# Optimization experiments

Measured on AMD Instinct MI355X. Metric: run time of the kernel, lower is better.

Reference implementation:

```python
import math
import jax, jax.numpy as jnp
from jax import lax
import numpy as np

D_MODEL = 1024
BATCH = 32
SEQ = 256
DEPTH = 2
DEC_BATCH = 8
DEC_SEQ = 4096
PAST_LEN = 512

GRID_W = 64
N_BRANCH = 4
BRANCH_W = 256
CONV_W = 3
GQA_HEADS = 4
GQA_KV_HEADS = 2
GQA_GROUP = GQA_HEADS // GQA_KV_HEADS
GQA_HEAD_DIM = 64
RET_HEADS = 4
RET_KEY_DIM = 64
RET_VAL_DIM = 64
RET_CHUNK = 128
DIFF_HEADS = 4
DIFF_HEAD_DIM = 32
Q_BLOCK = 128
ROPE_THETA = 10000.0
EPS = 1e-6
GQA_Q_W = GQA_HEADS * GQA_HEAD_DIM
GQA_KV_W = GQA_KV_HEADS * GQA_HEAD_DIM
RET_QK_W = RET_HEADS * RET_KEY_DIM
RET_V_W = RET_HEADS * RET_VAL_DIM
DIFF_QK_W = DIFF_HEADS * 2 * DIFF_HEAD_DIM
DIFF_V_W = DIFF_HEADS * 2 * DIFF_HEAD_DIM
IN_WIDTHS = (
    BRANCH_W, BRANCH_W, BRANCH_W, BRANCH_W,
    GQA_Q_W, GQA_KV_W, GQA_KV_W, BRANCH_W,
    RET_QK_W, RET_QK_W, RET_V_W, BRANCH_W,
    DIFF_QK_W, DIFF_QK_W, DIFF_V_W, BRANCH_W,
)
IN_W = sum(IN_WIDTHS)


def split_points():
    return [int(s) for s in np.cumsum(IN_WIDTHS)[:-1]]


def rms_norm(x, gain=None):
    xf = x.astype(jnp.float32)
    y = xf * lax.rsqrt(jnp.mean(xf * xf, axis=-1, keepdims=True) + EPS)
    if gain is not None:
        y = y * gain.astype(jnp.float32)
    return y.astype(x.dtype)


def axial_rope_tables(n_tokens, head_dim):
    rows = n_tokens // GRID_W
    row = jnp.repeat(jnp.arange(rows, dtype=jnp.float32), GRID_W)
    col = jnp.tile(jnp.arange(GRID_W, dtype=jnp.float32), rows)
    n_axis = head_dim // 4
    inv_freq = ROPE_THETA ** (-jnp.arange(n_axis, dtype=jnp.float32) / n_axis)
    ang = jnp.concatenate([row[:, None] * inv_freq, col[:, None] * inv_freq], axis=-1)
    return jnp.cos(ang), jnp.sin(ang)


def apply_rope(x, cos, sin):
    half = x.shape[-1] // 2
    shape = (1, x.shape[1]) + (1,) * (x.ndim - 3) + (half,)
    cos = cos.reshape(shape).astype(x.dtype)
    sin = sin.reshape(shape).astype(x.dtype)
    x1, x2 = x[..., :half], x[..., half:]
    return jnp.concatenate([x1 * cos - x2 * sin, x1 * sin + x2 * cos], axis=-1)


def map_query_blocks(fn, q):
    B, T = q.shape[:2]
    nb = T // Q_BLOCK
    qb = jnp.moveaxis(q.reshape((B, nb, Q_BLOCK) + q.shape[2:]), 1, 0)
    out = lax.map(fn, qb)
    return jnp.moveaxis(out, 0, 1).reshape((B, T) + out.shape[3:])


def gqa_attention(q, k, v):
    scale = GQA_HEAD_DIM ** -0.5

    def block(qb):
        s = jnp.einsum("bqhgd,bshd->bhgqs", qb, k).astype(jnp.float32) * scale
        p = jax.nn.softmax(s, axis=-1).astype(v.dtype)
        return jnp.einsum("bhgqs,bshd->bqhgd", p, v)

    return map_query_blocks(block, q)


def diff_attention(q, k, v, lam):
    scale = DIFF_HEAD_DIM ** -0.5

    def block(qb):
        s = jnp.einsum("bqhcd,bshcd->bhcqs", qb, k).astype(jnp.float32) * scale
        p = jax.nn.softmax(s, axis=-1)
        a = (p[:, :, 0] - lam * p[:, :, 1]).astype(v.dtype)
        return jnp.einsum("bhqs,bshe->bqhe", a, v)

    return map_query_blocks(block, q)


def short_conv_mixer(b_gate, c_gate, u, conv_w):
    g = c_gate * u
    gp = jnp.pad(g, ((0, 0), (1, 1), (0, 0)))
    y = gp[:, :-2] * conv_w[0] + gp[:, 1:-1] * conv_w[1] + gp[:, 2:] * conv_w[2]
    return b_gate * y


def retention_chunkwise(q, k, v, log_gamma, s0):
    B, T, H, _ = q.shape
    dv = v.shape[-1]
    n_chunks = T // RET_CHUNK
    pos = jnp.arange(RET_CHUNK, dtype=jnp.float32)
    lg = log_gamma.astype(jnp.float32)
    rel = pos[:, None] - pos[None, :]
    decay_mask = jnp.where(rel >= 0, jnp.exp(lg[:, None, None] * jnp.maximum(rel, 0.0)), 0.0)
    q_decay = jnp.exp(lg[None, :] * (pos[:, None] + 1.0))
    k_decay = jnp.exp(lg[None, :] * (RET_CHUNK - 1.0 - pos[:, None]))
    chunk_decay = jnp.exp(lg * RET_CHUNK)

    def to_chunks(a):
        a = a.astype(jnp.float32)
        return jnp.moveaxis(a.reshape(B, n_chunks, RET_CHUNK, H, a.shape[-1]), 1, 0)

    def step(S, blk):
        qc, kc, vc = blk
        scores = jnp.einsum("bihd,bjhd->bhij", qc, kc) * decay_mask
        o = jnp.einsum("bhij,bjhe->bihe", scores, vc)
        o = o + jnp.einsum("bihd,bhde->bihe", qc, S) * q_decay[None, :, :, None]
        S = S * chunk_decay[None, :, None, None] + jnp.einsum(
            "bjhd,bjhe->bhde", kc * k_decay[None, :, :, None], vc)
        return S, o

    s_final, o = lax.scan(step, s0.astype(jnp.float32), (to_chunks(q), to_chunks(k), to_chunks(v)))
    o = jnp.moveaxis(o, 0, 1).reshape(B, T, H, dv)
    return o, s_final


def mixer_sublayer(h, p, lambda_init, rope_gqa, rope_diff, cached):
    latent = cached is not None
    B, T, _ = h.shape
    z = h @ p["w_in"]
    (a_bg, a_cg, a_in, a_gate, g_q, g_k, g_v, g_gate,
     r_q, r_k, r_v, r_gate, d_q, d_k, d_v, d_gate) = jnp.split(z, split_points(), axis=-1)

    y_a = short_conv_mixer(a_bg, a_cg, a_in, p["conv_w"])

    gq = rms_norm(g_q.reshape(B, T, GQA_KV_HEADS, GQA_GROUP, GQA_HEAD_DIM), p["gqa_q_gain"])
    gk = rms_norm(g_k.reshape(B, T, GQA_KV_HEADS, GQA_HEAD_DIM), p["gqa_k_gain"])
    gv = g_v.reshape(B, T, GQA_KV_HEADS, GQA_HEAD_DIM)
    if latent:
        gq = apply_rope(gq, *rope_gqa)
        gk_all = jnp.concatenate([cached[0].astype(gk.dtype), apply_rope(gk, *rope_gqa)], axis=1)
        gv_all = jnp.concatenate([cached[1].astype(gv.dtype), gv], axis=1)
    else:
        gk_all, gv_all = gk, gv
    y_b = gqa_attention(gq, gk_all, gv_all).reshape(B, T, GQA_Q_W)

    rq = r_q.reshape(B, T, RET_HEADS, RET_KEY_DIM)
    rk = r_k.reshape(B, T, RET_HEADS, RET_KEY_DIM) * (RET_KEY_DIM ** -0.5)
    rv = r_v.reshape(B, T, RET_HEADS, RET_VAL_DIM)
    log_g = jax.nn.log_sigmoid(p["ret_decay"].astype(jnp.float32))
    if latent:
        s_fwd, s_bwd = cached[4][:, 0], cached[4][:, 1]
    else:
        s_fwd = s_bwd = jnp.zeros((B, RET_HEADS, RET_KEY_DIM, RET_VAL_DIM), jnp.float32)
    o_f, sf_new = retention_chunkwise(rq, rk, rv, log_g[0], s_fwd)
    o_b, sb_new = retention_chunkwise(jnp.flip(rq, 1), jnp.flip(rk, 1), jnp.flip(rv, 1), log_g[1], s_bwd)
    o_r = (o_f + jnp.flip(o_b, 1)).astype(h.dtype)
    y_c = rms_norm(o_r).reshape(B, T, RET_V_W)

    dq = d_q.reshape(B, T, DIFF_HEADS, 2, DIFF_HEAD_DIM)
    dk = d_k.reshape(B, T, DIFF_HEADS, 2, DIFF_HEAD_DIM)
    dv = d_v.reshape(B, T, DIFF_HEADS, 2 * DIFF_HEAD_DIM)
    lam_p = p["diff_lambda"].astype(jnp.float32)
    lam = jnp.exp(jnp.sum(lam_p[0] * lam_p[1])) - jnp.exp(jnp.sum(lam_p[2] * lam_p[3])) + lambda_init
    if latent:
        dq = apply_rope(dq, *rope_diff)
        dk_all = jnp.concatenate([cached[2].astype(dk.dtype), apply_rope(dk, *rope_diff)], axis=1)
        dv_all = jnp.concatenate([cached[3].astype(dv.dtype), dv], axis=1)
    else:
        dk_all, dv_all = dk, dv
    o_d = diff_attention(dq, dk_all, dv_all, lam)
    y_d = (rms_norm(o_d, p["diff_norm_gain"]) * (1.0 - lambda_init)).reshape(B, T, DIFF_V_W)

    branches = (y_a * jax.nn.silu(a_gate), y_b * jax.nn.silu(g_gate),
                y_c * jax.nn.silu(r_gate), y_d * jax.nn.silu(d_gate))
    gates = jax.nn.sigmoid(h @ p["w_mgate"])
    merged = None
    for i, y in enumerate(branches):
        term = gates[..., i * D_MODEL:(i + 1) * D_MODEL] * (y @ p["w_branch"][i])
        merged = term if merged is None else merged + term
    out = merged @ p["w_out"]
    if latent:
        return out, None
    ret_state = jnp.stack([sf_new, sb_new], axis=1).astype(h.dtype)
    return out, (gk, gv, dk, dv, ret_state)


def adaln_params(cond, w_ada_l, b_ada_l):
    mod = jax.nn.silu(cond) @ w_ada_l + b_ada_l
    return jnp.split(mod, 3, axis=-1)


def setup_inputs(seed: int = 0) -> dict:
    key = jax.random.key(seed)
    ks = jax.random.split(key, 24)
    f32 = jnp.float32

    def nrm(k, shape, s):
        return s * jax.random.normal(k, shape, f32)

    ret_logit = jnp.log(2.0 ** (5.0 + jnp.arange(RET_HEADS, dtype=f32)) - 1.0)
    return {
        "x_prompt": nrm(ks[0], (BATCH, SEQ, D_MODEL), 1.0),
        "x_sample": nrm(ks[1], (DEC_BATCH, DEC_SEQ, D_MODEL), 1.0),
        "cache_gqa_k": nrm(ks[2], (DEC_BATCH, DEPTH, PAST_LEN, GQA_KV_HEADS, GQA_HEAD_DIM), 1.0),
        "cache_gqa_v": nrm(ks[3], (DEC_BATCH, DEPTH, PAST_LEN, GQA_KV_HEADS, GQA_HEAD_DIM), 1.0),
        "cache_diff_k": nrm(ks[4], (DEC_BATCH, DEPTH, PAST_LEN, DIFF_HEADS, 2, DIFF_HEAD_DIM), 1.0),
        "cache_diff_v": nrm(ks[5], (DEC_BATCH, DEPTH, PAST_LEN, DIFF_HEADS, 2 * DIFF_HEAD_DIM), 1.0),
        "state_ret": nrm(ks[6], (DEC_BATCH, DEPTH, 2, RET_HEADS, RET_KEY_DIM, RET_VAL_DIM), 0.5),
        "c": nrm(ks[7], (DEC_BATCH, D_MODEL), 1.0),
        "c_ctx": nrm(ks[8], (D_MODEL,), 1.0),
        "w_ada": nrm(ks[9], (DEPTH, D_MODEL, 3 * D_MODEL), 0.3 * D_MODEL ** -0.5),
        "b_ada": nrm(ks[10], (DEPTH, 3 * D_MODEL), 0.01),
        "norm_gain": 1.0 + nrm(ks[11], (DEPTH, D_MODEL), 0.05),
        "w_in": nrm(ks[12], (DEPTH, D_MODEL, IN_W), D_MODEL ** -0.5),
        "conv_w": nrm(ks[13], (DEPTH, CONV_W, BRANCH_W), CONV_W ** -0.5),
        "gqa_q_gain": 1.0 + nrm(ks[14], (DEPTH, GQA_HEAD_DIM), 0.05),
        "gqa_k_gain": 1.0 + nrm(ks[15], (DEPTH, GQA_HEAD_DIM), 0.05),
        "ret_decay": ret_logit + nrm(ks[16], (DEPTH, 2, RET_HEADS), 0.1),
        "diff_lambda": nrm(ks[17], (DEPTH, 4, DIFF_HEAD_DIM), 0.1),
        "diff_norm_gain": 1.0 + nrm(ks[18], (DEPTH, 2 * DIFF_HEAD_DIM), 0.05),
        "w_branch": nrm(ks[19], (DEPTH, N_BRANCH, BRANCH_W, D_MODEL), BRANCH_W ** -0.5),
        "w_mgate": nrm(ks[20], (DEPTH, D_MODEL, N_BRANCH * D_MODEL), D_MODEL ** -0.5),
        "w_out": nrm(ks[21], (DEPTH, D_MODEL, D_MODEL), D_MODEL ** -0.5),
        "final_gain": 1.0 + nrm(ks[22], (D_MODEL,), 0.05),
    }


def reference(x_prompt, x_sample, cache_gqa_k, cache_gqa_v, cache_diff_k, cache_diff_v, state_ret,
              c, c_ctx, w_ada, b_ada, norm_gain, w_in, conv_w, gqa_q_gain, gqa_k_gain, ret_decay,
              diff_lambda, diff_norm_gain, w_branch, w_mgate, w_out, final_gain):
    n_lat = x_sample.shape[1]
    rope_gqa = axial_rope_tables(n_lat, GQA_HEAD_DIM)
    rope_diff = axial_rope_tables(n_lat, DIFF_HEAD_DIM)
    xp, xs = x_prompt, x_sample
    ctx_lists = ([], [], [], [], [])
    for l in range(DEPTH):
# ... rest of the reference not shown
```

## Files before the change

### kernel.hip

```cpp
#include <hip/hip_runtime.h>
#include <hip/hip_bf16.h>
#include <hip/hip_cooperative_groups.h>
#include <cstdio>
namespace cg = cooperative_groups;

typedef unsigned short u16;
using bf16x8 = __attribute__((ext_vector_type(8))) short;
using f32x16 = __attribute__((ext_vector_type(16))) float;
using u32x4 = __attribute__((ext_vector_type(4))) unsigned;
using u32x2 = __attribute__((ext_vector_type(2))) unsigned;

#define DI __device__ __forceinline__
#define MFMA32(a, b, c) __builtin_amdgcn_mfma_f32_32x32x16_bf16((a), (b), (c), 0, 0, 0)

#ifndef REP_A1
#define REP_A1 1
#endif
#ifndef REP_B2
#define REP_B2 1
#endif
#ifndef PIPE_C
#define PIPE_C true
#endif
constexpr int DM = 1024;
constexpr int INW = 3840;
constexpr int MC = 8192;
constexpr int MT = 40960;
constexpr int NKL = 4608;
constexpr int LSTR = 72;
constexpr float EPSN = 1e-6f;
constexpr int SMEM_BYTES = 2 * 2 * 128 * LSTR * 2;

constexpr size_t OUT_GK = 41943040ull;
constexpr size_t OUT_GV = 44040192ull;
constexpr size_t OUT_DK = 46137344ull;
constexpr size_t OUT_DV = 50331648ull;
constexpr size_t OUT_ST = 54525952ull;

constexpr size_t OFF_WinT = 0ull;
constexpr size_t OFF_WgT = 15728640ull;
constexpr size_t OFF_WbT = 32505856ull;
constexpr size_t OFF_WoT = 36700160ull;
constexpr size_t OFF_mod = 40894464ull;
constexpr size_t OFF_rope = 41115648ull;
constexpr size_t OFF_H = 41123840ull;
constexpr size_t OFF_Z = 125009920ull;
constexpr size_t OFF_KG = 439582720ull;
constexpr size_t OFF_VtG = 449019904ull;
constexpr size_t OFF_KD = 458457088ull;
constexpr size_t OFF_VtD = 477331456ull;
constexpr size_t OFF_VtGc = 496205824ull;
constexpr size_t OFF_VtDc = 498302976ull;
constexpr size_t OFF_VtRc = 502497280ull;
constexpr size_t OFF_VtRl = 506691584ull;
constexpr size_t OFF_U = 523468800ull;
constexpr size_t OFF_SinT = 565411840ull;
constexpr size_t OFF_Y = 586383360ull;
constexpr size_t OFF_bar = 670269440ull;
constexpr size_t WS_NEED = 670283264ull;
struct Params {
  const float *x_prompt, *x_sample, *cache_gk, *cache_gv, *cache_dk, *cache_dv, *state_ret, *c, *c_ctx, *w_ada, *b_ada,
      *norm_gain, *w_in, *conv_w, *q_gain, *k_gain, *ret_decay, *diff_lambda, *diff_gain, *w_branch, *w_mgate, *w_out, *final_gain;
  float* out;
  unsigned char* ws;
};

typedef float f32x2 __attribute__((ext_vector_type(2)));
typedef __bf16 bf16x2_t __attribute__((ext_vector_type(2)));
typedef const Params __attribute__((address_space(4))) CPar;
DI CPar& PP() { CPar* q = (CPar*)__builtin_amdgcn_kernarg_segment_ptr(); asm volatile("" : "+s"(q)); return *q; }
DI unsigned pack2(float a, float b) {
  const f32x2 v = {a, b};
  return __builtin_bit_cast(unsigned, __builtin_convertvector(v, bf16x2_t));
}
DI u16 f2bf(float a) { return (u16)(pack2(a, 0.f) & 0xffffu); }
DI float bflo(unsigned v) { return __uint_as_float(v << 16); }
DI float bfhi(unsigned v) { return __uint_as_float(v & 0xffff0000u); }
DI float silu_f(float x) { return x / (1.f + __expf(-x)); }
DI float sigmoid_f(float x) { return 1.f / (1.f + __expf(-x)); }
DI f32x16 zero16() { f32x16 z; _Pragma("unroll") for (int i = 0; i < 16; ++i) z[i] = 0.f; return z; }
DI int otid() { int t = (int)__builtin_amdgcn_workitem_id_x(); asm volatile("" : "+v"(t)); return t; }
DI int vblock() { const int b = (int)blockIdx.x, g = (int)gridDim.x; return ((g & 7) == 0) ? (b & 7) * (g >> 3) + (b >> 3) : b; }
DI size_t tix(int r, int k, int ksl) { return ((size_t)((r >> 7) * ksl + (k >> 5)) << 12) + ((r & 127) << 5) + (k & 31); }
#define XB_TMO      128
#define XB_XCNT(j)  (256  + 64 * (j))
#define XB_XSUB(j)  (1280 + 64 * (j))
#define XB_XGEN(j)  (2304 + 64 * (j))
#define XB_TOP      3328
#define XB_TOPGEN   3392
#define XCD_BAR_WORDS 3456
#define XB_SPIN_CAP (1u << 18)
#define LAS __attribute__((address_space(3)))

__device__ __forceinline__ unsigned xb_ld(unsigned* p)              { return __hip_atomic_load(p, __ATOMIC_RELAXED, __HIP_MEMORY_SCOPE_AGENT); }
__device__ __forceinline__ unsigned xb_add(unsigned* p, unsigned v) { return __hip_atomic_fetch_add(p, v, __ATOMIC_RELAXED, __HIP_MEMORY_SCOPE_AGENT); }
__device__ __forceinline__ unsigned xb_xcc_id() { return (unsigned)__builtin_amdgcn_s_getreg((3 << 11) | 20) & 0xFu; }
#define XB_SPIN(cond, bar) do { unsigned _sp = 0; while (cond) { __builtin_amdgcn_s_sleep(1); \
    if ((++_sp & 255u) == 0u) { if (xb_ld(&(bar)[XB_TMO])) break; if (_sp > XB_SPIN_CAP) { atomicAdd(&(bar)[XB_TMO], 1u); break; } } } } while (0)

struct XcdBarrier {
    unsigned* bar; unsigned x;
    volatile LAS unsigned* st;
};

__device__ __forceinline__ XcdBarrier xcd_barrier_post(unsigned* bar, volatile LAS unsigned* st) {
    XcdBarrier b; b.bar = bar; b.x = xb_xcc_id(); b.st = st;
    if (threadIdx.x == 0) (void)xb_add(&bar[XB_XCNT(b.x)], 1u);
    return b;
}
__device__ __forceinline__ void xcd_barrier_complete(unsigned* bar, unsigned x, unsigned& nloc, unsigned& nx) {
    const unsigned G = gridDim.x * gridDim.y * gridDim.z;
    unsigned sum, cnt, mine, sp = 0u;
    for (;;) {
        sum = 0u; cnt = 0u; mine = 0u;
#pragma unroll
        for (unsigned j = 0; j < 16; ++j) { const unsigned c = xb_ld(&bar[XB_XCNT(j)]); sum += c; cnt += (c > 0u) ? 1u : 0u; mine = (j == x) ? c : mine; }
        if (sum == G) break;
        __builtin_amdgcn_s_sleep(1);
        if ((++sp & 255u) == 0u) { if (xb_ld(&bar[XB_TMO])) break; if (sp > XB_SPIN_CAP) { atomicAdd(&bar[XB_TMO], 1u); break; } }
    }
    nloc = mine > 0u ? mine : 1u; nx = cnt > 0u ? cnt : 1u;
}

__device__ __forceinline__ void xcd_barrier(const XcdBarrier& b) {
    asm volatile("s_waitcnt vmcnt(0)" ::: "memory");
    __syncthreads();
    if (threadIdx.x == 0) {
        unsigned* bar = b.bar;
        __builtin_amdgcn_s_waitcnt(0);
        unsigned nloc = b.st[0], nx = b.st[1];
        if (nloc == 0u) { xcd_barrier_complete(bar, b.x, nloc, nx); b.st[0] = nloc; b.st[1] = nx; }
        const unsigned old = xb_add(&bar[XB_XSUB(b.x)], 1u);
        const unsigned gen = old / nloc;
        if (old + 1u == (gen + 1u) * nloc) {
            __builtin_amdgcn_fence(__ATOMIC_RELEASE, "agent");
            asm volatile("s_waitcnt vmcnt(0)" ::: "memory");
            const unsigned og = xb_add(&bar[XB_TOP], 1u);
            const unsigned tg = og / nx;
            if (og + 1u == (tg + 1u) * nx) xb_add(&bar[XB_TOPGEN], 1u);
            else XB_SPIN(xb_ld(&bar[XB_TOPGEN]) == tg, bar);
            __builtin_amdgcn_fence(__ATOMIC_ACQUIRE, "agent");
            xb_add(&bar[XB_XGEN(b.x)], 1u);
// ... 255 lines not shown
      const float rinv = rsqrtf(ss * (1.f / 64.f) + EPSN);
      _Pragma("unroll") for (int a = 0; a < 2; ++a)
        _Pragma("unroll") for (int i = 0; i < 4; ++i) {
          const float4 g = *(const float4*)(gain + a * 32 + 8 * i + 4 * hf);
          v[a][4 * i + 0] *= rinv * g.x; v[a][4 * i + 1] *= rinv * g.y; v[a][4 * i + 2] *= rinv * g.z; v[a][4 * i + 3] *= rinv * g.w;
        }
    };
    auto rope64 = [&]() {
      const int trow = t >> 6, tcol = t & 63;
      const float2* rp = (const float2*)((float*)(p.ws + OFF_rope));
      _Pragma("unroll") for (int r = 0; r < 16; ++r) {
        const int j = 8 * (r >> 2) + 4 * hf + (r & 3);
        const int pos = ((r >> 2) < 2) ? trow : tcol;
        const float2 cs = rp[pos * 16 + (j & 15)];
        const float x1 = v[0][r], x2 = v[1][r];
        v[0][r] = x1 * cs.x - x2 * cs.y;
        v[1][r] = x1 * cs.y + x2 * cs.x;
      }
    };
    auto rope32 = [&]() {
      const int trow = t >> 6, tcol = t & 63;
      const float2* rp = (const float2*)((float*)(p.ws + OFF_rope));
      _Pragma("unroll") for (int a = 0; a < 2; ++a)
        _Pragma("unroll") for (int r = 0; r < 8; ++r) {
          const int j = 8 * (r >> 2) + 4 * hf + (r & 3);
          const int pos = ((r >> 2) == 0) ? trow : tcol;
          const float2 cs = rp[pos * 16 + 2 * (j & 7)];
          const float x1 = v[a][r], x2 = v[a][r + 8];
          v[a][r] = x1 * cs.x - x2 * cs.y;
          v[a][r + 8] = x1 * cs.y + x2 * cs.x;
        }
    };
    auto store_nat = [&](u16* dst) {
      _Pragma("unroll") for (int a = 0; a < 2; ++a)
        _Pragma("unroll") for (int i = 0; i < 4; ++i)
          *(uint2*)(stg + l31 * 68 + a * 32 + 8 * i + 4 * hf) = make_uint2(pack2(v[a][4 * i], v[a][4 * i + 1]), pack2(v[a][4 * i + 2], v[a][4 * i + 3]));
      const unsigned long long dp = (unsigned long long)dst;
      _Pragma("unroll") for (int j = 0; j < 8; ++j) {
        const int row = (lane >> 4) + 4 * j;
        const unsigned lo = __shfl((unsigned)dp, row), hi = __shfl((unsigned)(dp >> 32), row);
        u16* rp = (u16*)(((unsigned long long)hi << 32) | lo);
        const uint2 val = *(const uint2*)(stg + row * 68 + (lane & 15) * 4);
        *(uint2*)(rp + (lane & 15) * 4) = val;
      }
    };
    auto store_f32 = [&](float* dst) {
      _Pragma("unroll") for (int a = 0; a < 2; ++a)
        _Pragma("unroll") for (int i = 0; i < 4; ++i)
          *(float4*)(dst + a * 32 + 8 * i + 4 * hf) = make_float4(v[a][4 * i], v[a][4 * i + 1], v[a][4 * i + 2], v[a][4 * i + 3]);
    };
    auto store_T = [&](u16* dst, int ld) {
      _Pragma("unroll") for (int a = 0; a < 2; ++a)
        _Pragma("unroll") for (int r = 0; r < 16; ++r) dst[(size_t)NLOC(a, r) * ld] = f2bf(v[a][r]);
    };

    u16* zrow = ((u16*)(p.ws + OFF_Z)) + (size_t)m * INW + nbase;
    if (nbase < 1024) {
      store_nat(zrow);
    } else if (nbase < 1280) {
      rmsn(p.q_gain + l * 64);
      if (!ctx) rope64();
      store_nat(zrow);
    } else if (nbase < 1408) {
      const int kvh = (nbase - 1280) >> 6;
      rmsn(p.k_gain + l * 64);
      if (ctx) {
        store_f32(p.out + OUT_GK + ((size_t)(bb * 2 + l) * 256 + t) * 128 + kvh * 64);
        store_nat(zrow);
      } else {
        rope64();
        store_nat(((u16*)(p.ws + OFF_KG)) + ((size_t)bb * NKL + 512 + t) * 128 + kvh * 64);
      }
    } else if (nbase < 1536) {
      const int kvh = (nbase - 1408) >> 6;
      if (ctx) {
        store_f32(p.out + OUT_GV + ((size_t)(bb * 2 + l) * 256 + t) * 128 + kvh * 64);
        store_T(((u16*)(p.ws + OFF_VtGc)) + ((size_t)(bb * 2 + kvh) * 64) * 256 + kperm(t), 256);
      } else {
        store_T(((u16*)(p.ws + OFF_VtG)) + ((size_t)(bb * 2 + kvh) * 64) * NKL + 512 + kperm(t), NKL);
      }
    } else if (nbase < 2048) {
      store_nat(zrow);
    } else if (nbase < 2304) {
      _Pragma("unroll") for (int a = 0; a < 2; ++a)
        _Pragma("unroll") for (int r = 0; r < 16; ++r) v[a][r] *= 0.125f;
      store_nat(zrow);
    } else if (nbase < 2560) {
      const int hh = (nbase - 2304) >> 6;
      store_nat(zrow);
      if (ctx) store_T(((u16*)(p.ws + OFF_VtRc)) + ((size_t)(bb * 4 + hh) * 64) * 256 + kperm(t), 256);
      else store_T(((u16*)(p.ws + OFF_VtRl)) + ((size_t)(bb * 4 + hh) * 64) * 4096 + kperm(t), 4096);
    } else if (nbase < 2816) {
      store_nat(zrow);
    } else if (nbase < 3072) {
      if (!ctx) rope32();
      store_nat(zrow);
    } else if (nbase < 3328) {
      const int cb = nbase - 3072;
      if (ctx) {
        store_f32(p.out + OUT_DK + ((size_t)(bb * 2 + l) * 256 + t) * 256 + cb);
        store_nat(zrow);
      } else {
        rope32();
        store_nat(((u16*)(p.ws + OFF_KD)) + ((size_t)bb * NKL + 512 + t) * 256 + cb);
      }
    } else if (nbase < 3584) {
      const int cb = nbase - 3328, hh = cb >> 6;
      if (ctx) {
        store_f32(p.out + OUT_DV + ((size_t)(bb * 2 + l) * 256 + t) * 256 + cb);
        store_T(((u16*)(p.ws + OFF_VtDc)) + ((size_t)(bb * 4 + hh) * 64) * 256 + kperm(t), 256);
      } else {
        store_T(((u16*)(p.ws + OFF_VtD)) + ((size_t)(bb * 4 + hh) * 64) * NKL + 512 + kperm(t), NKL);
      }
    } else {
      store_nat(zrow);
    }
  }
}

DI void phaseA1(CPar& p, int l, unsigned char* smem) {
  const int w = otid() >> 6, wn = w >> 1, wt = w & 1;
  for (int tile = vblock(); tile < 30 * 160; tile += gridDim.x) {
    const int grp = tile / 800, rem = tile - grp * 800;
    const int tm = rem / 5, tn = grp * 5 + (rem - tm * 5);
    f32x16 acc[2][4];
    _Pragma("unroll") for (int a = 0; a < 2; ++a)
      _Pragma("unroll") for (int b = 0; b < 4; ++b) acc[a][b] = zero16();
    gemm_acc<4>(((u16*)(p.ws + OFF_WinT)) + (size_t)l * 3840 * 1024 + ((size_t)(tn * 32) << 12), ((u16*)(p.ws + OFF_H)) + ((size_t)(tm * 2 * 32) << 12), 32 * 4096, 32, acc, (u16*)smem);
    a1_epilogue<4>(p, l, tn * 128 + wn * 64, tm * 256 + wt * 128, acc, smem);
    __syncthreads();
  }
}

DI void ld8(const u16* ptr, float (&f)[8]) {
  const uint4 v = *(const uint4*)ptr;
  f[0] = bflo(v.x); f[1] = bfhi(v.x); f[2] = bflo(v.y); f[3] = bfhi(v.y);
  f[4] = bflo(v.z); f[5] = bfhi(v.z); f[6] = bflo(v.w); f[7] = bfhi(v.w);
}

DI void conv_items(CPar& p, int l) {
  const int gt = blockIdx.x * 256 + otid(), nt = gridDim.x * 256;
  const float* cw = p.conv_w + l * 768;
  for (int idx = gt; idx < MT * 32; idx += nt) {
    const int m = idx >> 5, c8 = (idx & 31) * 8;
    int t, T;
    if (m < MC) { t = m & 255; T = 256; } else { t = (m - MC) & 4095; T = 4096; }
    const u16* zr = ((u16*)(p.ws + OFF_Z)) + (size_t)m * INW + c8;
    float bg[8], gt8[8], cgc[8], uc[8], gp[8], gn[8];
    ld8(zr, bg); ld8(zr + 768, gt8); ld8(zr + 256, cgc); ld8(zr + 512, uc);
    if (t > 0) { float a[8], b[8]; ld8(zr - INW + 256, a); ld8(zr - INW + 512, b); _Pragma("unroll") for (int i = 0; i < 8; ++i) gp[i] = a[i] * b[i]; }
    else { _Pragma("unroll") for (int i = 0; i < 8; ++i) gp[i] = 0.f; }
    if (t < T - 1) { float a[8], b[8]; ld8(zr + INW + 256, a); ld8(zr + INW + 512, b); _Pragma("unroll") for (int i = 0; i < 8; ++i) gn[i] = a[i] * b[i]; }
    else { _Pragma("unroll") for (int i = 0; i < 8; ++i) gn[i] = 0.f; }
    float y[8];
    _Pragma("unroll") for (int i = 0; i < 8; ++i) {
      const float w0 = cw[c8 + i], w1 = cw[256 + c8 + i], w2 = cw[512 + c8 + i];
      const float g = cgc[i] * uc[i];
      y[i] = bg[i] * (w0 * gp[i] + w1 * g + w2 * gn[i]) * silu_f(gt8[i]);
    }
    *(uint4*)(((u16*)(p.ws + OFF_Y)) + tix(m, c8, 32)) = make_uint4(pack2(y[0], y[1]), pack2(y[2], y[3]), pack2(y[4], y[5]), pack2(y[6], y[7]));
  }
}

DI float log_gamma(CPar& p, int l, int dir, int h) {
  const float x = p.ret_decay[(l * 2 + dir) * 4 + h];
  return -log1pf(expf(-x));
}

DI void ret_decode(int item, bool& ctx, int& bb, int& h, int& c, int& m0) {
  if (item < 256) { ctx = true; c = item & 1; h = (item >> 1) & 3; bb = item >> 3; m0 = bb * 256 + c * 128; }
  else { const int it = item - 256; ctx = false; c = it & 31; h = (it >> 5) & 3; bb = it >> 7; m0 = MC + bb * 4096 + c * 128; }
}

DI void r1_items(CPar& p, int l, unsigned char* smem) {
  const int tid = otid();
  u16* sK = (u16*)smem;
  u16* sV = sK + 128 * 64;
  float* wf = (float*)(sV + 128 * 64);
  float* wb = wf + 128;
  for (int item = blockIdx.x; item < 1280; item += gridDim.x) {
    bool ctx; int bb, h, c, m0;
    ret_decode(item, ctx, bb, h, c, m0);
    const float lgf = log_gamma(p, l, 0, h), lgb = log_gamma(p, l, 1, h);
    __syncthreads();
    _Pragma("unroll") for (int i = 0; i < 4; ++i) {
      const int cidx = tid + 256 * i, row = cidx >> 3, kc = cidx & 7;
      const u16* zr = ((u16*)(p.ws + OFF_Z)) + (size_t)(m0 + row) * INW + h * 64 + kc * 8;
      *(uint4*)(sK + row * 64 + kc * 8) = *(const uint4*)(zr + 2048);
      *(uint4*)(sV + row * 64 + kc * 8) = *(const uint4*)(zr + 2304);
    }
    if (tid < 128) { wf[tid] = expf(lgf * (float)(127 - tid)); wb[tid] = expf(lgb * (float)tid); }
    __syncthreads();
    const int dk0 = (tid >> 4) * 4, dv0 = (tid & 15) * 4;
    float uf[4][4], ub[4][4];
    _Pragma("unroll") for (int i = 0; i < 4; ++i)
      _Pragma("unroll") for (int j = 0; j < 4; ++j) { uf[i][j] = 0.f; ub[i][j] = 0.f; }
    for (int j = 0; j < 128; ++j) {
      const uint2 kv = *(const uint2*)(sK + j * 64 + dk0);
      const uint2 vv = *(const uint2*)(sV + j * 64 + dv0);
      const float k4[4] = {bflo(kv.x), bfhi(kv.x), bflo(kv.y), bfhi(kv.y)};
      const float v4[4] = {bflo(vv.x), bfhi(vv.x), bflo(vv.y), bfhi(vv.y)};
      const float a = wf[j], b = wb[j];
      _Pragma("unroll") for (int i = 0; i < 4; ++i) {
        const float kf = k4[i] * a, kb = k4[i] * b;
        _Pragma("unroll") for (int q = 0; q < 4; ++q) { uf[i][q] += kf * v4[q]; ub[i][q] += kb * v4[q]; }
      }
    }
    float* uo = ((float*)(p.ws + OFF_U)) + (size_t)item * 2 * 4096;
    _Pragma("unroll") for (int i = 0; i < 4; ++i) {
      *(float4*)(uo + (dk0 + i) * 64 + dv0) = make_float4(uf[i][0], uf[i][1], uf[i][2], uf[i][3]);
      *(float4*)(uo + 4096 + (dk0 + i) * 64 + dv0) = make_float4(ub[i][0], ub[i][1], ub[i][2], ub[i][3]);
    }
  }
}

template <bool CTX>
DI void r2_item(CPar& p, int l, int bi) {
  const int tid = otid();
  const int eb = bi & 15, dir = (bi >> 4) & 1, h = (bi >> 5) & 3, bb = bi >> 7;
  const int ep = eb * 256 + tid;
  const int dv = ep >> 6, dk = ep & 63;
  const int e = dk * 64 + dv;
  constexpr int nch = CTX ? 2 : 32;
  const int base = CTX ? (bb * 4 + h) * 2 : 256 + (bb * 4 + h) * 32;
  const float gC = expf(log_gamma(p, l, dir, h) * 128.f);
  float S = CTX ? 0.f : p.state_ret[((((size_t)bb * 2 + l) * 2 + dir) * 4 + h) * 4096 + e];
  float u[nch];
  _Pragma("unroll") for (int i = 0; i < nch; ++i) {
    const int c = dir ? (nch - 1 - i) : i;
    u[i] = ((float*)(p.ws + OFF_U))[((size_t)(base + c) * 2 + dir) * 4096 + e];
  }
  _Pragma("unroll") for (int i = 0; i < nch; ++i) {
    const int c = dir ? (nch - 1 - i) : i;
    ((u16*)(p.ws + OFF_SinT))[((size_t)(base + c) * 2 + dir) * 4096 + ep] = f2bf(S);
    S = S * gC + u[i];
  }
  if (CTX) p.out[OUT_ST + ((((size_t)bb * 2 + l) * 2 + dir) * 4 + h) * 4096 + e] = S;
}

template <bool DIFF>
DI void attn_item(CPar& p, int l, bool ctx, int bb, int unit, int qb, unsigned char* smem) {
  const int tid = otid(), lane = tid & 63, w = tid >> 6, l31 = lane & 31, hf = lane >> 5;
  const int qi = w & 1, qs = w >> 1;
  const int mq = (ctx ? bb * 256 : MC + bb * 4096) + qb * 64 + qs * 32 + l31;
  const int nkeys = ctx ? 256 : NKL;
  const u16* Kp; const u16* Vt; int ldk, ldv;
  if (!DIFF) {
    if (ctx) { Kp = ((u16*)(p.ws + OFF_Z)) + (size_t)(bb * 256) * INW + 1280 + unit * 64; ldk = INW; Vt = ((u16*)(p.ws + OFF_VtGc)) + ((size_t)(bb * 2 + unit) * 64) * 256; ldv = 256; }
    else { Kp = ((u16*)(p.ws + OFF_KG)) + (size_t)bb * NKL * 128 + unit * 64; ldk = 128; Vt = ((u16*)(p.ws + OFF_VtG)) + ((size_t)(bb * 2 + unit) * 64) * NKL; ldv = NKL; }
  } else {
    if (ctx) { Kp = ((u16*)(p.ws + OFF_Z)) + (size_t)(bb * 256) * INW + 3072 + unit * 64; ldk = INW; Vt = ((u16*)(p.ws + OFF_VtDc)) + ((size_t)(bb * 4 + unit) * 64) * 256; ldv = 256; }
    else { Kp = ((u16*)(p.ws + OFF_KD)) + (size_t)bb * NKL * 256 + unit * 64; ldk = 256; Vt = ((u16*)(p.ws + OFF_VtD)) + ((size_t)(bb * 4 + unit) * 64) * NKL; ldv = NKL; }
  }
  constexpr int NS = DIFF ? 2 : 4;
  bf16x8 qf[NS];
  {
    const u16* zq = ((u16*)(p.ws + OFF_Z)) + (size_t)mq * INW + (DIFF ? 2816 + unit * 64 + qi * 32 : 1024 + (unit * 2 + qi) * 64) + hf * 8;
    _Pragma("unroll") for (int s = 0; s < NS; ++s) qf[s] = *(const bf16x8*)(zq + s * 16);
  }
  const float sc = (DIFF ? 0.17677669529663687f : 0.125f) * 1.4426950408889634f;
  f32x16 O[2];
  O[0] = zero16(); O[1] = zero16();
  float mref = -1e30f, lsum = 0.f;

  char* smb = (char*)smem;
  constexpr int STGB = 16384;
  const int lr = tid >> 3, gch = (tid & 7) ^ ((lr >> 1) & 7);
  const u16* gk = Kp + (size_t)lr * ldk + gch * 8;
  const u16* gv = Vt + (size_t)lr * ldv + gch * 8;
  const int wv = __builtin_amdgcn_readfirstlane(w);
  char* smw = smb + wv * 1024;
  const u16* pk0 = gk; const u16* pk1 = gk + (size_t)32 * ldk;
  const u16* pv0 = gv; const u16* pv1 = gv + (size_t)32 * ldv;
  const size_t kstep = (size_t)64 * ldk;
#define ATT_STAGE(ST) do { \
    __builtin_amdgcn_global_load_lds((const unsigned*)pk0, (unsigned*)(smw + (ST) * STGB), 16, 0, 0); pk0 += kstep; \
    __builtin_amdgcn_global_load_lds((const unsigned*)pk1, (unsigned*)(smw + (ST) * STGB + 4096), 16, 0, 0); pk1 += kstep; \
    __builtin_amdgcn_global_load_lds((const unsigned*)pv0, (unsigned*)(smw + (ST) * STGB + 8192), 16, 0, 0); pv0 += 64; \
    __builtin_amdgcn_global_load_lds((const unsigned*)pv1, (unsigned*)(smw + (ST) * STGB + 8192 + 4096), 16, 0, 0); pv1 += 64; \
  } while (0)
  const int nt = nkeys >> 6;
  __syncthreads();
  VMWAIT(0);
  ATT_STAGE(0); ATT_STAGE(1);
  const int sw = (l31 >> 1) & 7;
  const int kq0 = DIFF ? qi * 4 : 0;
  const f32x16 zc = {0.f, 0.f, 0.f, 0.f, 0.f, 0.f, 0.f, 0.f, 0.f, 0.f, 0.f, 0.f, 0.f, 0.f, 0.f, 0.f};
  auto softmax_pv = [&](f32x16 (&S)[2], const char* sV) {
    bf16x8 vfr[2][4];
    _Pragma("unroll") for (int a = 0; a < 2; ++a)
      _Pragma("unroll") for (int s2 = 0; s2 < 4; ++s2)
        vfr[a][s2] = *(const bf16x8*)(sV + (a * 32 + l31) * 128 + (((2 * s2 + hf) ^ sw) << 4));
    float mx = S[0][0];
    _Pragma("unroll") for (int k2 = 0; k2 < 2; ++k2)
// ... 249 lines not shown
  }
}

template <int TB>
DI void d_epilogue(CPar& p, int l, int tm, int nb0, f32x16 (&acc)[2][TB]) {
  const int lane = otid() & 63, w = otid() >> 6, wn = w >> 1, wt = w & 1, l31 = lane & 31, hf = lane >> 5;
  const int m0 = tm * 128 + wn * 64;
  const int j = m0 < MC ? 0 : 1 + ((m0 - MC) >> 12);
  const float* gate = ((float*)(p.ws + OFF_mod)) + (l * 9 + j) * 3072 + 2048;
  const float* xsrc = (l == 0) ? (m0 < MC ? p.x_prompt : p.x_sample - (size_t)MC * 1024) : p.out;
  _Pragma("unroll") for (int b = 0; b < TB; ++b) {
    const int n = (TB == 2) ? nb0 + wt * 64 + b * 32 + l31 : nb0 + (b >> 1) * 128 + wt * 64 + (b & 1) * 32 + l31;
    const float gv = gate[n];
    const size_t o0 = (size_t)(m0 + 4 * hf) * 1024 + n;
    const float* xp = xsrc + o0;
    float* op = p.out + o0;
    _Pragma("unroll") for (int a = 0; a < 2; ++a)
      _Pragma("unroll") for (int i = 0; i < 4; ++i) {
        float xv[4];
        _Pragma("unroll") for (int q = 0; q < 4; ++q) xv[q] = xp[q * 1024];
        _Pragma("unroll") for (int q = 0; q < 4; ++q) op[q * 1024] = xv[q] + gv * acc[a][b][4 * i + q];
        xp += 8 * 1024; op += 8 * 1024;
        asm volatile("" : "+v"(xp), "+v"(op));
      }
  }
}

DI void phaseD(CPar& p, int l, unsigned char* smem) {
  const u16* Mg = ((u16*)(p.ws + OFF_Z));
  const u16* Wo = ((u16*)(p.ws + OFF_WoT)) + (size_t)l * 1024 * 1024;
  for (int tile = vblock(); tile < 1024 + 512; tile += gridDim.x) {
    if (tile < 1024) {
      const int np = tile & 3, tm = tile >> 2;
      f32x16 acc[2][4];
      _Pragma("unroll") for (int a = 0; a < 2; ++a)
        _Pragma("unroll") for (int b = 0; b < 4; ++b) acc[a][b] = zero16();
      gemm_acc<4, true>(Mg + ((size_t)(tm * 32) << 12), Wo + ((size_t)(np * 2 * 32) << 12), 32 * 4096, 32, acc, (u16*)smem);
      d_epilogue<4>(p, l, tm, np * 256, acc);
    } else {
      const int t2 = tile - 1024, big = 1024 + (t2 >> 1), np = big & 3, tm = big >> 2, tn = np * 2 + (t2 & 1);
      f32x16 acc[2][2];
      _Pragma("unroll") for (int a = 0; a < 2; ++a)
        _Pragma("unroll") for (int b = 0; b < 2; ++b) acc[a][b] = zero16();
      gemm_acc<2>(Mg + ((size_t)(tm * 32) << 12), Wo + ((size_t)(tn * 32) << 12), 0, 32, acc, (u16*)smem);
      d_epilogue<2>(p, l, tm, tn * 128, acc);
    }
  }
}

DI void phaseFinal(CPar& p) {
  const int tid = otid(), lane = tid & 63;
  const int gw = blockIdx.x * 4 + (tid >> 6), nw = gridDim.x * 4;
  for (int row = gw; row < MT; row += nw) {
    float* xr = p.out + (size_t)row * 1024;
    float4 v[4];
    float ss = 0.f;
    _Pragma("unroll") for (int i = 0; i < 4; ++i) {
      v[i] = ((const float4*)xr)[lane + 64 * i];
      ss += v[i].x * v[i].x + v[i].y * v[i].y + v[i].z * v[i].z + v[i].w * v[i].w;
    }
    ss = wave_sum(ss);
    const float rstd = rsqrtf(ss * (1.f / 1024.f) + EPSN);
    _Pragma("unroll") for (int i = 0; i < 4; ++i) {
      const float4 g = *(const float4*)(p.final_gain + 4 * (lane + 64 * i));
      ((float4*)xr)[lane + 64 * i] = make_float4(v[i].x * rstd * g.x, v[i].y * rstd * g.y, v[i].z * rstd * g.z, v[i].w * rstd * g.w);
    }
  }
}

__global__ void __launch_bounds__(256, 2) hybrid_megakernel(Params p_unused) {
  cg::grid_group grid = cg::this_grid();
  __shared__ __attribute__((aligned(16))) unsigned char smem[SMEM_BYTES];
  __shared__ uint4 xb_words;
  if (threadIdx.x == 0) xb_words = make_uint4(0u, 0u, 0u, 0u);
  __syncthreads();
  XcdBarrier xb = xcd_barrier_post(((unsigned*)(PP().ws + OFF_bar)), (volatile LAS unsigned*)&xb_words);
  phase0(PP(), smem);
  grid.sync();
  _Pragma("unroll 1") for (int l = 0; l < 2; ++l) {
    phaseA0(PP(), l);
    xcd_barrier(xb);
    phaseA1(PP(), l, smem);
    xcd_barrier(xb);
    conv_items(PP(), l);
    r1_items(PP(), l, smem);
    xcd_barrier(xb);
    for (int rep = 0; rep < REP_B2; ++rep)
    for (int it = vblock(); it < 1024 + 1024 + 2048 + 256 + 512 + 4096; it += gridDim.x) {
      if (it < 1024) r2_item<false>(PP(), l, it);
      else if (it < 2048) { const int i = it - 1024; attn_item<false>(PP(), l, false, i >> 7, (i >> 6) & 1, i & 63, smem); }
      else if (it < 4096) { const int i = it - 2048; attn_item<true>(PP(), l, false, i >> 8, (i >> 6) & 3, i & 63, smem); }
      else if (it < 4352) { const int i = it - 4096; attn_item<false>(PP(), l, true, i >> 3, (i >> 2) & 1, i & 3, smem); }
      else if (it < 4864) { const int i = it - 4352; attn_item<true>(PP(), l, true, i >> 4, (i >> 2) & 3, i & 3, smem); }
      else r2_item<true>(PP(), l, it - 4864);
    }
    xcd_barrier(xb);
    for (int it = vblock(); it < 1280; it += gridDim.x) r3_item(PP(), l, it, smem);
    xcd_barrier(xb);
    phaseC(PP(), l, smem);
    xcd_barrier(xb);
    phaseD(PP(), l, smem);
    xcd_barrier(xb);
  }
  phaseFinal(PP());
}

extern "C" void kernel_launch(void* const* d_in, const int* in_sizes, int n_in, void* d_out, int out_size, void* d_ws, size_t ws_size,
                              hipStream_t stream) {
  static int grid_blocks = 0;
  if (!grid_blocks) {
    int dev = 0, cus = 0, per_cu = 0;
    (void)hipGetDevice(&dev);
    (void)hipDeviceGetAttribute(&cus, hipDeviceAttributeMultiprocessorCount, dev);
    (void)hipOccupancyMaxActiveBlocksPerMultiprocessor(&per_cu, hybrid_megakernel, 256, 0);
    if (per_cu > 2) per_cu = 2;
    if (per_cu < 1) per_cu = 1;
    grid_blocks = cus * per_cu;
  }
  Params p{};
  const float** fin = (const float**)&p.x_prompt;
  for (int i = 0; i < 23; ++i) fin[i] = (const float*)d_in[i];
  p.out = (float*)d_out;
  p.ws = (unsigned char*)d_ws;
  const size_t off = WS_NEED;
  if (off > ws_size) { fprintf(stderr, "workspace too small: need %zu have %zu\n", off, ws_size); return; }
  (void)hipMemsetAsync(p.ws + OFF_bar, 0, XCD_BAR_WORDS * 4, stream);
  void* args[] = {&p};
  hipError_t e = hipLaunchCooperativeKernel((void*)hybrid_megakernel, dim3(grid_blocks), dim3(256), args, 0, stream);
  if (e != hipSuccess) fprintf(stderr, "cooperative launch failed: %s (grid %d)\n", hipGetErrorString(e), grid_blocks);
}
```

Baseline: 4.761 ms.

## Compute retention chunk states with MFMA and move conv into dynamic tail

The A1 epilogue now also writes a transposed copy of the retention keys. The per-chunk retention state K^T·(decay-weighted V) is then computed with bf16 32x32x16 MFMA instructions instead of a scalar FMA loop that staged K and V through shared memory. The decay weights are folded into V in bf16 before the matrix multiply, which adds rounding compared with the fp32 path. The convolution pass moves out of the r1 phase and runs after the B2 phase through an atomic work counter, so blocks that finish attention early pick up conv work.

Result: faster. 4.659 ms (-2.2%).

```diff
diff --git a/kernel.hip b/kernel.hip
--- a/kernel.hip
+++ b/kernel.hip
@@ -57,7 +57,10 @@
 constexpr size_t OFF_SinT = 565411840ull;
 constexpr size_t OFF_Y = 586383360ull;
 constexpr size_t OFF_bar = 670269440ull;
-constexpr size_t WS_NEED = 670283264ull;
+constexpr size_t OFF_KtRc = 670283264ull;
+constexpr size_t OFF_KtRl = 674477568ull;
+constexpr size_t OFF_tctr = 691254784ull;
+constexpr size_t WS_NEED = 691255040ull;
 struct Params {
   const float *x_prompt, *x_sample, *cache_gk, *cache_gv, *cache_dk, *cache_dv, *state_ret, *c, *c_ctx, *w_ada, *b_ada,
       *norm_gain, *w_in, *conv_w, *q_gain, *k_gain, *ret_decay, *diff_lambda, *diff_gain, *w_branch, *w_mgate, *w_out, *final_gain;
@@ -479,9 +482,12 @@
     } else if (nbase < 2048) {
       store_nat(zrow);
     } else if (nbase < 2304) {
+      const int hh = (nbase - 2048) >> 6;
       _Pragma("unroll") for (int a = 0; a < 2; ++a)
         _Pragma("unroll") for (int r = 0; r < 16; ++r) v[a][r] *= 0.125f;
       store_nat(zrow);
+      if (ctx) store_T(((u16*)(p.ws + OFF_KtRc)) + ((size_t)(bb * 4 + hh) * 64) * 256 + kperm(t), 256);
+      else store_T(((u16*)(p.ws + OFF_KtRl)) + ((size_t)(bb * 4 + hh) * 64) * 4096 + kperm(t), 4096);
     } else if (nbase < 2560) {
       const int hh = (nbase - 2304) >> 6;
       store_nat(zrow);
@@ -535,8 +541,8 @@
   f[4] = bflo(v.z); f[5] = bfhi(v.z); f[6] = bflo(v.w); f[7] = bfhi(v.w);
 }
 
-DI void conv_items(CPar& p, int l) {
-  const int gt = blockIdx.x * 256 + otid(), nt = gridDim.x * 256;
+DI void conv_item(CPar& p, int l, int item) {
+  const int gt = item * 256 + otid(), nt = MT * 32;
   const float* cw = p.conv_w + l * 768;
   for (int idx = gt; idx < MT * 32; idx += nt) {
     const int m = idx >> 5, c8 = (idx & 31) * 8;
@@ -570,43 +576,38 @@
 }
 
 DI void r1_items(CPar& p, int l, unsigned char* smem) {
-  const int tid = otid();
-  u16* sK = (u16*)smem;
-  u16* sV = sK + 128 * 64;
-  float* wf = (float*)(sV + 128 * 64);
-  float* wb = wf + 128;
+  const int tid = otid(), lane = tid & 63, w = tid >> 6, l31 = lane & 31, hf = lane >> 5;
+  const int ti = w >> 1, tj = w & 1;
+  const float LOG2E = 1.4426950408889634f;
   for (int item = blockIdx.x; item < 1280; item += gridDim.x) {
     bool ctx; int bb, h, c, m0;
     ret_decode(item, ctx, bb, h, c, m0);
-    const float lgf = log_gamma(p, l, 0, h), lgb = log_gamma(p, l, 1, h);
-    __syncthreads();
-    _Pragma("unroll") for (int i = 0; i < 4; ++i) {
-      const int cidx = tid + 256 * i, row = cidx >> 3, kc = cidx & 7;
-      const u16* zr = ((u16*)(p.ws + OFF_Z)) + (size_t)(m0 + row) * INW + h * 64 + kc * 8;
-      *(uint4*)(sK + row * 64 + kc * 8) = *(const uint4*)(zr + 2048);
-      *(uint4*)(sV + row * 64 + kc * 8) = *(const uint4*)(zr + 2304);
-    }
-    if (tid < 128) { wf[tid] = expf(lgf * (float)(127 - tid)); wb[tid] = expf(lgb * (float)tid); }
-    __syncthreads();
-    const int dk0 = (tid >> 4) * 4, dv0 = (tid & 15) * 4;
-    float uf[4][4], ub[4][4];
-    _Pragma("unroll") for (int i = 0; i < 4; ++i)
-      _Pragma("unroll") for (int j = 0; j < 4; ++j) { uf[i][j] = 0.f; ub[i][j] = 0.f; }
-    for (int j = 0; j < 128; ++j) {
-      const uint2 kv = *(const uint2*)(sK + j * 64 + dk0);
-      const uint2 vv = *(const uint2*)(sV + j * 64 + dv0);
-      const float k4[4] = {bflo(kv.x), bfhi(kv.x), bflo(kv.y), bfhi(kv.y)};
-      const float v4[4] = {bflo(vv.x), bfhi(vv.x), bflo(vv.y), bfhi(vv.y)};
-      const float a = wf[j], b = wb[j];
-      _Pragma("unroll") for (int i = 0; i < 4; ++i) {
-        const float kf = k4[i] * a, kb = k4[i] * b;
-        _Pragma("unroll") for (int q = 0; q < 4; ++q) { uf[i][q] += kf * v4[q]; ub[i][q] += kb * v4[q]; }
-      }
-    }
-    float* uo = ((float*)(p.ws + OFF_U)) + (size_t)item * 2 * 4096;
-    _Pragma("unroll") for (int i = 0; i < 4; ++i) {
-      *(float4*)(uo + (dk0 + i) * 64 + dv0) = make_float4(uf[i][0], uf[i][1], uf[i][2], uf[i][3]);
-      *(float4*)(uo + 4096 + (dk0 + i) * 64 + dv0) = make_float4(ub[i][0], ub[i][1], ub[i][2], ub[i][3]);
+    const float lf2 = log_gamma(p, l, 0, h) * LOG2E, lb2 = log_gamma(p, l, 1, h) * LOG2E;
+    const int ld = ctx ? 256 : 4096;
+    const size_t hb = ctx ? ((size_t)(bb * 4 + h) * 64) * 256 + c * 128 : ((size_t)(bb * 4 + h) * 64) * 4096 + c * 128;
+    const u16* Kt = (ctx ? (const u16*)(p.ws + OFF_KtRc) : (const u16*)(p.ws + OFF_KtRl)) + hb + (size_t)(ti * 32 + l31) * ld + 8 * hf;
+    const u16* Vt = (ctx ? (const u16*)(p.ws + OFF_VtRc) : (const u16*)(p.ws + OFF_VtRl)) + hb + (size_t)(tj * 32 + l31) * ld + 8 * hf;
+    f32x16 Uf = zero16(), Ub = zero16();
+    _Pragma("unroll") for (int s8 = 0; s8 < 8; ++s8) {
+      const bf16x8 af = *(const bf16x8*)(Kt + 16 * s8);
+      const u32x4 bv = *(const u32x4*)(Vt + 16 * s8);
+      u32x4 bfw, bbw;
+      _Pragma("unroll") for (int q = 0; q < 4; ++q) {
+        const int j0 = 16 * s8 + 8 * ((2 * q) >> 2) + 4 * hf + ((2 * q) & 3);
+        const float v0 = bflo(bv[q]), v1 = bfhi(bv[q]);
+        const float wf0 = __builtin_amdgcn_exp2f(lf2 * (float)(127 - j0)), wf1 = __builtin_amdgcn_exp2f(lf2 * (float)(126 - j0));
+        const float wb0 = __builtin_amdgcn_exp2f(lb2 * (float)j0), wb1 = __builtin_amdgcn_exp2f(lb2 * (float)(j0 + 1));
+        bfw[q] = pack2(v0 * wf0, v1 * wf1);
+        bbw[q] = pack2(v0 * wb0, v1 * wb1);
+      }
+      Uf = MFMA32(af, __builtin_bit_cast(bf16x8, bfw), Uf);
+      Ub = MFMA32(af, __builtin_bit_cast(bf16x8, bbw), Ub);
+    }
+    float* uo = ((float*)(p.ws + OFF_U)) + (size_t)item * 2 * 4096 + tj * 32 + l31;
+    _Pragma("unroll") for (int r = 0; r < 16; ++r) {
+      const int dk = ti * 32 + 8 * (r >> 2) + 4 * hf + (r & 3);
+      uo[dk * 64] = Uf[r];
+      uo[4096 + dk * 64] = Ub[r];
     }
   }
 }
@@ -1022,7 +1023,6 @@
     xcd_barrier(xb);
     phaseA1(PP(), l, smem);
     xcd_barrier(xb);
-    conv_items(PP(), l);
     r1_items(PP(), l, smem);
     xcd_barrier(xb);
     for (int rep = 0; rep < REP_B2; ++rep)
@@ -1033,6 +1033,18 @@
       else if (it < 4352) { const int i = it - 4096; attn_item<false>(PP(), l, true, i >> 3, (i >> 2) & 1, i & 3, smem); }
       else if (it < 4864) { const int i = it - 4352; attn_item<true>(PP(), l, true, i >> 4, (i >> 2) & 3, i & 3, smem); }
       else r2_item<true>(PP(), l, it - 4864);
+    }
+    {
+      unsigned* ctr = (unsigned*)(PP().ws + OFF_tctr) + l;
+      volatile LAS unsigned* slot = (volatile LAS unsigned*)&xb_words + 2;
+      for (;;) {
+        __syncthreads();
+        if (threadIdx.x == 0) *slot = __hip_atomic_fetch_add(ctr, 1u, __ATOMIC_RELAXED, __HIP_MEMORY_SCOPE_AGENT);
+        __syncthreads();
+        const int it = (int)*slot;
+        if (it >= MT * 32 / 256) break;
+        conv_item(PP(), l, it);
+      }
     }
     xcd_barrier(xb);
     for (int it = vblock(); it < 1280; it += gridDim.x) r3_item(PP(), l, it, smem);
@@ -1065,6 +1077,7 @@
   const size_t off = WS_NEED;
   if (off > ws_size) { fprintf(stderr, "workspace too small: need %zu have %zu\n", off, ws_size); return; }
   (void)hipMemsetAsync(p.ws + OFF_bar, 0, XCD_BAR_WORDS * 4, stream);
+  (void)hipMemsetAsync(p.ws + OFF_tctr, 0, 256, stream);
   void* args[] = {&p};
   hipError_t e = hipLaunchCooperativeKernel((void*)hybrid_megakernel, dim3(grid_blocks), dim3(256), args, 0, stream);
   if (e != hipSuccess) fprintf(stderr, "cooperative launch failed: %s (grid %d)\n", hipGetErrorString(e), grid_blocks);
```
